# Kernel optimization log

Measured on AMD Instinct MI355X. Metric: run time of the kernel, lower is better.

Reference implementation:

```python
"""Hybrid bidirectional encoder layer (Hymba-style parallel head groups), applied with shared
weights to two request batches.

Inputs:
  x_prompt (BATCH, SEQ, D_MODEL), x_sample (DEC_BATCH, DEC_SEQ, D_MODEL), plus layer weights
  stacked along a leading DEPTH axis.
Outputs:
  (y_prompt (BATCH, SEQ, D_MODEL), y_sample (DEC_BATCH, DEC_SEQ, D_MODEL))

Per layer:
  h = RMSNorm(x); one combined input projection -> [q | k | v | conformer GLU input]
  group A: windowed (+-128) grouped-query attention, QK-norm, ALiBi, learned per-head sink,
           computed in banded 128-query blocks against 384-key bands
  group B: Conformer conv module: GLU -> depthwise conv (31, centred) -> LayerNorm -> swish
  x += concat(A, B) @ W_out   (W_out rows of group B act as the Conformer final pointwise projection)
  x += W_down( silu(dwconv3(h2 W_gate)) * (h2 W_up) ),  h2 = RMSNorm(x)
"""
import jax, jax.numpy as jnp
from jax import lax
import numpy as np

D_MODEL = 1024
BATCH = 8
SEQ = 2048
DEPTH = 1
DEC_BATCH = 2
DEC_SEQ = 8192

HEAD_DIM = 64
N_HEADS = 8
N_KV_HEADS = 2
ATTN_W = N_HEADS * HEAD_DIM
KV_W = N_KV_HEADS * HEAD_DIM
CONV_W = D_MODEL - ATTN_W
CONV_K = 31
WINDOW = 128
BLOCK = 128
D_FF = 2816
FFN_CONV_K = 3
IN_W = ATTN_W + 2 * KV_W + 2 * CONV_W
NEG_INF = -1e30


def _rms(x, g, eps=1e-6):
    xf = x.astype(jnp.float32)
    y = xf * lax.rsqrt(jnp.mean(xf * xf, axis=-1, keepdims=True) + eps)
    return (y * g.astype(jnp.float32)).astype(x.dtype)


def _layernorm(x, g, b, eps=1e-5):
    xf = x.astype(jnp.float32)
    mu = jnp.mean(xf, axis=-1, keepdims=True)
    var = jnp.mean(jnp.square(xf - mu), axis=-1, keepdims=True)
    y = (xf - mu) * lax.rsqrt(var + eps)
    return (y * g.astype(jnp.float32) + b.astype(jnp.float32)).astype(x.dtype)


def _dwconv(x, w, b):
    K, C = w.shape
    y = lax.conv_general_dilated(
        x, w[:, None, :].astype(x.dtype), window_strides=(1,),
        padding=[(K // 2, K // 2)], dimension_numbers=("NWC", "WIO", "NWC"),
        feature_group_count=C)
    return y + b.astype(x.dtype)


def _alibi_slopes(n):
    return jnp.asarray(np.array([2.0 ** (-8.0 * (h + 1) / n) for h in range(n)], dtype=np.float32))


def _window_attention(q, k, v, sink):
    B, T, H, hd = q.shape
    KVH = k.shape[2]
    G = H // KVH
    nb = T // BLOCK
    qb = q.reshape(B, nb, BLOCK, KVH, G, hd).astype(jnp.float32)

    def band(t):
        tb = t.reshape(B, nb, BLOCK, KVH, hd)
        tp = jnp.pad(tb, ((0, 0), (1, 1), (0, 0), (0, 0), (0, 0)))
        return jnp.concatenate([tp[:, :-2], tp[:, 1:-1], tp[:, 2:]], axis=2)

    kb = band(k).astype(jnp.float32)
    vb = band(v)
    s = jnp.einsum("bnqkgd,bnskd->bnkgqs", qb, kb) * (hd ** -0.5)

    blk = jnp.arange(nb)[:, None]
    qpos = blk * BLOCK + jnp.arange(BLOCK)[None, :]
    kpos = (blk - 1) * BLOCK + jnp.arange(3 * BLOCK)[None, :]
    dist = jnp.abs(qpos[:, :, None] - kpos[:, None, :])
    valid = (dist <= WINDOW) & (kpos[:, None, :] >= 0) & (kpos[:, None, :] < T)
    slopes = _alibi_slopes(H).reshape(KVH, G)
    bias = -slopes[None, :, :, None, None] * dist[:, None, None].astype(jnp.float32)
    s = jnp.where(valid[:, None, None], s + bias[None], NEG_INF)

    sink_col = jnp.broadcast_to(sink.astype(jnp.float32).reshape(1, 1, KVH, G, 1, 1), s.shape[:-1] + (1,))
    p = jax.nn.softmax(jnp.concatenate([s, sink_col], axis=-1), axis=-1)[..., :-1]
    o = jnp.einsum("bnkgqs,bnskd->bnqkgd", p.astype(v.dtype), vb)
    return o.reshape(B, T, H * hd)


def _layer(x, norm1_g, w_in, q_norm_g, k_norm_g, attn_sink, conv_dw_w, conv_dw_b,
           conv_ln_g, conv_ln_b, w_out, norm2_g, ffn_w_gate, ffn_w_up, ffn_dw_w,
           ffn_dw_b, ffn_w_down):
    B, T, _ = x.shape
    h = _rms(x, norm1_g)
    proj = h @ w_in
    q, k, v, c = jnp.split(proj, [ATTN_W, ATTN_W + KV_W, ATTN_W + 2 * KV_W], axis=-1)
    q = _rms(q.reshape(B, T, N_HEADS, HEAD_DIM), q_norm_g)
    k = _rms(k.reshape(B, T, N_KV_HEADS, HEAD_DIM), k_norm_g)
    v = v.reshape(B, T, N_KV_HEADS, HEAD_DIM)
    attn = _window_attention(q, k, v, attn_sink)
    a, gate = jnp.split(c, 2, axis=-1)
    u = a * jax.nn.sigmoid(gate)
    u = _dwconv(u, conv_dw_w, conv_dw_b)
    u = jax.nn.silu(_layernorm(u, conv_ln_g, conv_ln_b))
    x = x + jnp.concatenate([attn, u], axis=-1) @ w_out
    h2 = _rms(x, norm2_g)
    g = jax.nn.silu(_dwconv(h2 @ ffn_w_gate, ffn_dw_w, ffn_dw_b))
    x = x + (g * (h2 @ ffn_w_up)) @ ffn_w_down
    return x


def _trunk(x, norm1_g, w_in, q_norm_g, k_norm_g, attn_sink, conv_dw_w, conv_dw_b,
           conv_ln_g, conv_ln_b, w_out, norm2_g, ffn_w_gate, ffn_w_up, ffn_dw_w,
           ffn_dw_b, ffn_w_down):
    for l in range(DEPTH):
        x = _layer(x, norm1_g[l], w_in[l], q_norm_g[l], k_norm_g[l], attn_sink[l],
                   conv_dw_w[l], conv_dw_b[l], conv_ln_g[l], conv_ln_b[l], w_out[l],
                   norm2_g[l], ffn_w_gate[l], ffn_w_up[l], ffn_dw_w[l], ffn_dw_b[l],
                   ffn_w_down[l])
    return x


def setup_inputs(seed: int = 0) -> dict:
    key = jax.random.key(seed)
    ks = jax.random.split(key, 20)
    f32 = jnp.float32
    nrm = lambda k, shape, s: jax.random.normal(k, shape, dtype=f32) * s
    L = DEPTH
    return {
        "x_prompt": nrm(ks[0], (BATCH, SEQ, D_MODEL), 1.0),
        "x_sample": nrm(ks[1], (DEC_BATCH, DEC_SEQ, D_MODEL), 1.0),
        "norm1_g": 1.0 + nrm(ks[2], (L, D_MODEL), 0.02),
        "w_in": nrm(ks[3], (L, D_MODEL, IN_W), D_MODEL ** -0.5),
        "q_norm_g": 1.0 + nrm(ks[4], (L, HEAD_DIM), 0.02),
        "k_norm_g": 1.0 + nrm(ks[5], (L, HEAD_DIM), 0.02),
        "attn_sink": nrm(ks[6], (L, N_HEADS), 0.5),
        "conv_dw_w": nrm(ks[7], (L, CONV_K, CONV_W), CONV_K ** -0.5),
        "conv_dw_b": nrm(ks[8], (L, CONV_W), 0.02),
        "conv_ln_g": 1.0 + nrm(ks[9], (L, CONV_W), 0.02),
        "conv_ln_b": nrm(ks[10], (L, CONV_W), 0.02),
        "w_out": nrm(ks[11], (L, D_MODEL, D_MODEL), D_MODEL ** -0.5),
        "norm2_g": 1.0 + nrm(ks[12], (L, D_MODEL), 0.02),
        "ffn_w_gate": nrm(ks[13], (L, D_MODEL, D_FF), D_MODEL ** -0.5),
        "ffn_w_up": nrm(ks[14], (L, D_MODEL, D_FF), D_MODEL ** -0.5),
        "ffn_dw_w": nrm(ks[15], (L, FFN_CONV_K, D_FF), FFN_CONV_K ** -0.5),
        "ffn_dw_b": nrm(ks[16], (L, D_FF), 0.02),
        "ffn_w_down": nrm(ks[17], (L, D_FF, D_MODEL), D_FF ** -0.5),
    }


def reference(x_prompt, x_sample, norm1_g, w_in, q_norm_g, k_norm_g, attn_sink, conv_dw_w,
              conv_dw_b, conv_ln_g, conv_ln_b, w_out, norm2_g, ffn_w_gate, ffn_w_up,
              ffn_dw_w, ffn_dw_b, ffn_w_down):
    y_prompt = _trunk(x_prompt, norm1_g, w_in, q_norm_g, k_norm_g, attn_sink, conv_dw_w,
                      conv_dw_b, conv_ln_g, conv_ln_b, w_out, norm2_g, ffn_w_gate, ffn_w_up,
                      ffn_dw_w, ffn_dw_b, ffn_w_down)
    y_sample = _trunk(x_sample, norm1_g, w_in, q_norm_g, k_norm_g, attn_sink, conv_dw_w,
                      conv_dw_b, conv_ln_g, conv_ln_b, w_out, norm2_g, ffn_w_gate, ffn_w_up,
                      ffn_dw_w, ffn_dw_b, ffn_w_down)
    return (y_prompt, y_sample)
```

## Files before the change

### kernel.hip

```cpp
#include <hip/hip_runtime.h>
#include <hip/hip_cooperative_groups.h>
#include <cstdio>
#include <cstdint>
namespace cg = cooperative_groups;
namespace pg8 {
#define PG8_LAS __attribute__((address_space(3)))
typedef unsigned short bf16_t;
typedef short bf16x8 __attribute__((ext_vector_type(8)));
typedef float f32x4 __attribute__((ext_vector_type(4)));
typedef unsigned u32x4 __attribute__((ext_vector_type(4)));
constexpr int BM = 256, BK = 64, HALF = 128, HTB = HALF * BK * 2  , STAGE_BYTES = 8 * HTB, NXCD = 8, WGM = 8;

__host__ __device__ __forceinline__ int lds_byte(int r, int c) { const int st = (r >> 4) * 2 + (c >> 5), rr = r & 15, cc = c & 31, ob = rr * 64 + cc * 2; return st * 1024 + (ob ^ (((ob >> 9) & 1) << 5)); }
__host__ __device__ __forceinline__ void stage_rc(int b, int& R, int& C) { const int st = b / 1024, sb = b % 1024, swz = sb ^ (((sb >> 9) & 1) << 5); R = (st >> 1) * 16 + swz / 64; C = (st & 1) * 32 + (swz % 64) / 2; }
__host__ __device__ __forceinline__ int perm32(int rho) { const int n = rho >> 4, i = rho & 15; return 8 * (i >> 2) + 4 * n + (i & 3); }

struct Unit { int pm, pn; };
struct Gemm { const bf16_t* A; const bf16_t* Bt; int M, N, K; };

struct StaticOrder {
    int nM, nN, nwg, G, c;
    __host__ __device__ void init(int M, int N, int G_, int c_) { nM = M / BM; nN = N / BM; nwg = nM * nN; G = G_; c = c_; }
    __host__ __device__ bool next(int i, Unit& u) const {
        const long L = (long)i * G + c; if (L >= nwg) return false;
        int wgid = (int)L; { const int q = nwg / NXCD, r = nwg % NXCD, xcd = wgid % NXCD, off = wgid / NXCD; wgid = (xcd < r ? xcd * (q + 1) : r * (q + 1) + (xcd - r) * q) + off; }
        const int nig = WGM * nN, gid = wgid / nig, fm = gid * WGM, gsz = (nM - fm) < WGM ? (nM - fm) : WGM;
        u.pm = fm + ((wgid % nig) % gsz); u.pn = (wgid % nig) / gsz; return true;
    }
    __device__ __forceinline__ void a_ready(const Unit&) const {}
    __device__ __forceinline__ void done(const Unit&) const {}
};

__device__ __forceinline__ unsigned cvt_pk_bf16(float lo, float hi) { unsigned r; asm volatile("v_cvt_pk_bf16_f32 %0, %1, %2" : "=v"(r) : "v"(lo), "v"(hi)); return r; }
typedef float f32x2 __attribute__((ext_vector_type(2)));
constexpr int M_TOK = 32768, DM = 1024, M_PROMPT = 16384, T_PROMPT = 2048, T_SAMPLE = 8192, DFF = 2816;
constexpr float LOG2E = 1.4426950408889634f;
constexpr float QSCALE = 0.125f * LOG2E;
__device__ __forceinline__ void seq_bounds(int row, int& s0, int& s1) {
    if (row < M_PROMPT) { s0 = row & ~(T_PROMPT - 1); s1 = s0 + T_PROMPT; }
    else { s0 = M_PROMPT + ((row - M_PROMPT) & ~(T_SAMPLE - 1)); s1 = s0 + T_SAMPLE; }
}
__device__ __forceinline__ float fast_sigmoid(float v) { return __builtin_amdgcn_rcpf(1.0f + __builtin_amdgcn_exp2f(-LOG2E * v)); }
__device__ __forceinline__ float fast_silu(float v) { return v * fast_sigmoid(v); }

struct EpiInProj {
    static constexpr bool PERM = true, AFTER_DRAIN = false;
    bf16_t* Q; bf16_t* Kb; bf16_t* VT; bf16_t* U; const float* gq; const float* gk;
// ... 47 lines not shown
                                vt[(size_t)(d0 + 2) * M_TOK + row] = (bf16_t)(p23 & 0xffffu); vt[(size_t)(d0 + 3) * M_TOK + row] = (bf16_t)(p23 >> 16);
                            }
                    }
            }
        } else {
            bf16_t* dst = U + (size_t)(u.pn - 3) * 128 + 32 * wc + 8 * fq;
#pragma unroll
            for (int ai = 0; ai < 2; ++ai)
#pragma unroll
                for (int m = 0; m < 4; ++m) {
                    f32x4 o[2];
#pragma unroll
                    for (int n = 0; n < 2; ++n) { const f32x4 a = acc[ai][0][m][n], g = acc[ai][1][m][n];
#pragma unroll
                        for (int j = 0; j < 4; ++j) o[n][j] = a[j] * fast_sigmoid(g[j]); }
                    u32x4 w; w.x = cvt_pk_bf16(o[0][0], o[0][1]); w.y = cvt_pk_bf16(o[0][2], o[0][3]); w.z = cvt_pk_bf16(o[1][0], o[1][1]); w.w = cvt_pk_bf16(o[1][2], o[1][3]);
                    *(u32x4*)(dst + (size_t)(row0 + ai * HALF + m * 16) * 512) = w;
                }
        }
    }
};

struct EpiOutProj {
    static constexpr bool PERM = false, AFTER_DRAIN = false;
    const float* xp; const float* xs; float* out; bf16_t* x1b; float* ssq; PG8_LAS float* red;
    __device__ __forceinline__ void operator()(f32x4 (&acc)[2][2][4][2], const Unit& u, int wr, int wc, int fr, int fq) const {
        asm volatile("" : "+v"(fr), "+v"(fq));
        const int row0 = u.pm * BM + wr * 64 + fr, col0 = u.pn * BM + wc * 32 + 4 * fq;
        const float* xb = (u.pm * BM < M_PROMPT) ? xp : (xs - (size_t)M_PROMPT * DM);
#pragma unroll
        for (int ai = 0; ai < 2; ++ai)
#pragma unroll
            for (int m = 0; m < 4; ++m) {
                const int row = row0 + ai * HALF + m * 16; const size_t ro = (size_t)row * DM + col0; float s = 0.f;
#pragma unroll
                for (int bj = 0; bj < 2; ++bj)
#pragma unroll
                    for (int n = 0; n < 2; ++n) {
                        const f32x4 v = acc[ai][bj][m][n] + *(const f32x4*)(xb + ro + bj * HALF + n * 16);
                        *(f32x4*)(out + ro + bj * HALF + n * 16) = v;
                        s += (v[0] * v[0] + v[1] * v[1]) + (v[2] * v[2] + v[3] * v[3]);
                        uint2 w; w.x = cvt_pk_bf16(v[0], v[1]); w.y = cvt_pk_bf16(v[2], v[3]);
                        *(uint2*)(x1b + ro + bj * HALF + n * 16) = w;
                    }
                s += __shfl_xor(s, 16); s += __shfl_xor(s, 32);
                if (fq == 0) red[(ai * HALF + wr * 64 + m * 16 + fr) * 4 + wc] = s;
            }
        __syncthreads();
        const int t = threadIdx.x;
        if (t < 256) { const f32x4 v = *(const PG8_LAS f32x4*)(red + t * 4); ssq[(size_t)(u.pm * BM + t) * 4 + u.pn] = (v[0] + v[1]) + (v[2] + v[3]); }
    }
};

struct EpiGateUp {
    static constexpr bool PERM = true, AFTER_DRAIN = false;
    bf16_t* act; float* ge; float* ue; const float* ssq; const float* cw; const float* cb; int ncols, chbase;
    __device__ __forceinline__ void operator()(f32x4 (&acc)[2][2][4][2], const Unit& u, int wr, int wc, int fr, int fq) const {
        asm volatile("" : "+v"(fr), "+v"(fq));
        const int lane = fr + 16 * fq;
        const int ch0 = u.pn * 128 + 32 * wc + 8 * fq;
        const int lprev = (lane & 48) | ((fr + 15) & 15), lnext = (lane & 48) | ((fr + 1) & 15);
#pragma unroll
        for (int ai = 0; ai < 2; ++ai) {
            const int crow0 = u.pm * BM + ai * HALF + wr * 64;
            const int chunk = crow0 >> 6;
#pragma unroll
            for (int m = 0; m < 4; ++m) {
                const f32x4 a = *(const f32x4*)(ssq + (size_t)(crow0 + m * 16 + fr) * 4);
                const float t = (a[0] + a[1]) + (a[2] + a[3]);
                const float rstd = __builtin_amdgcn_rsqf(t * (1.0f / 1024.0f) + 1e-6f);
#pragma unroll
                for (int n = 0; n < 2; ++n) { acc[ai][0][m][n] *= rstd; acc[ai][1][m][n] *= rstd; }
            }
            if (fr < 2) {
                float* g = ge + ((size_t)chunk * 4 + fr) * ncols + ch0;
                *(f32x4*)g = acc[ai][0][0][0]; *(f32x4*)(g + 4) = acc[ai][0][0][1];
                if (fr == 0) { float* q = ue + ((size_t)chunk * 2) * ncols + ch0; *(f32x4*)q = acc[ai][1][0][0]; *(f32x4*)(q + 4) = acc[ai][1][0][1]; }
            }
            if (fr >= 14) {
// ... 16 lines not shown
#pragma unroll
                    for (int m = 0; m < 4; ++m) { R[m] = __shfl(acc[ai][0][m][n][j], lprev); L[m] = __shfl(acc[ai][0][m][n][j], lnext); }
#pragma unroll
                    for (int m = 0; m < 4; ++m) {
                        const float pv = (m > 0 && fr == 0) ? R[m > 0 ? m - 1 : 0] : R[m];
                        const float nx = (m < 3 && fr == 15) ? L[m < 3 ? m + 1 : 3] : L[m];
                        const float cv = bb[j] + w0[j] * pv + w1[j] * acc[ai][0][m][n][j] + w2[j] * nx;
                        o[m][j] = fast_silu(cv) * acc[ai][1][m][n][j];
                    }
                }
#pragma unroll
                for (int m = 0; m < 4; ++m) {
                    const bool edge = (m == 0 && fr == 0) || (m == 3 && fr == 15);
                    if (!edge) { uint2 w; w.x = cvt_pk_bf16(o[m][0], o[m][1]); w.y = cvt_pk_bf16(o[m][2], o[m][3]);
                        *(uint2*)(act + (size_t)(crow0 + m * 16 + fr) * ncols + ch0 + 4 * n) = w; }
                }
                __builtin_amdgcn_sched_barrier(0);
            }
        }
    }
};

struct EpiDown {
    static constexpr bool PERM = false, AFTER_DRAIN = false;
    float* out;
    __device__ __forceinline__ void operator()(f32x4 (&acc)[2][2][4][2], const Unit& u, int wr, int wc, int fr, int fq) const {
        asm volatile("" : "+v"(fr), "+v"(fq));
        const int row0 = u.pm * BM + wr * 64 + fr, col0 = u.pn * BM + wc * 32 + 4 * fq;
#pragma unroll
        for (int ai = 0; ai < 2; ++ai)
#pragma unroll
            for (int m = 0; m < 4; ++m) { float* rowp = out + (size_t)(row0 + ai * HALF + m * 16) * DM + col0;
#pragma unroll
                for (int bj = 0; bj < 2; ++bj)
#pragma unroll
                    for (int n = 0; n < 2; ++n) { f32x4* p = (f32x4*)(rowp + bj * HALF + n * 16); *p = *p + acc[ai][bj][m][n]; } }
    }
};
template <class Epi, class Sched, bool ALIGN_EPI = false, bool SP2 = false>
__device__ __forceinline__ void gemm_phase(PG8_LAS unsigned char* lds, const Gemm g, const Sched& S, const Epi& E) {
    const int tid = threadIdx.x, wid = __builtin_amdgcn_readfirstlane(tid >> 6), lane = tid & 63, wr = wid >> 2, wc = wid & 3, fr = lane & 15, fq = lane >> 4;
    const int K = g.K, nt = K / BK;
    unsigned voffA[2], voffB[2];
#pragma unroll
    for (int i = 0; i < 2; ++i) { int R, C; stage_rc(tid * 16 + i * 8192, R, C); const int Rb = Epi::PERM ? ((R & ~31) + perm32(R & 31)) : R;
        voffA[i] = (unsigned)(R * K + C) * 2u; voffB[i] = (unsigned)(Rb * K + C) * 2u; }
    const size_t kstep = (size_t)(BK * 2);
    const size_t hstep = (size_t)HALF * K * 2;
    const size_t tstep = 2 * hstep;
    const unsigned ldsw = (unsigned)wid * 1024u;
    const int aoff = lds_byte(wr * 64 + fr, fq * 8), boff = lds_byte(wc * 32 + fr, fq * 8);
#define PG8_SA(b, h) (((b) * 2 + (h)) * HTB)
#define PG8_SB(b, h) ((4 + (b) * 2 + (h)) * HTB)
#define PG8_STAGE(bufoff, gbase, voff) do { _Pragma("unroll") for (int _i = 0; _i < 2; ++_i) \
        __builtin_amdgcn_global_load_lds((const unsigned*)((const char*)(gbase) + (voff)[_i]), (PG8_LAS unsigned*)(lds + (bufoff) + ldsw + _i * 8192), 16, 0, 0); } while (0)
#define PG8_LDA(dst, b, h) do { _Pragma("unroll") for (int m = 0; m < 4; ++m) _Pragma("unroll") for (int k = 0; k < 2; ++k) dst[m][k] = *(const PG8_LAS bf16x8*)(lds + PG8_SA(b, h) + aoff + m * 2048 + k * 1024); } while (0)
#define PG8_LDB(dst, b, h) do { _Pragma("unroll") for (int n = 0; n < 2; ++n) _Pragma("unroll") for (int k = 0; k < 2; ++k) dst[n][k] = *(const PG8_LAS bf16x8*)(lds + PG8_SB(b, h) + boff + n * 2048 + k * 1024); } while (0)
#define PG8_MMA(ai, bj, At, Bt) do { __builtin_amdgcn_s_setprio(1); _Pragma("unroll") for (int m = 0; m < 4; ++m) _Pragma("unroll") for (int n = 0; n < 2; ++n) _Pragma("unroll") for (int k = 0; k < 2; ++k) \
        acc[ai][bj][m][n] = __builtin_amdgcn_mfma_f32_16x16x32_bf16(Bt[n][k], At[m][k], acc[ai][bj][m][n], 0, 0, 0); __builtin_amdgcn_s_setprio(0); } while (0)
// ... 87 lines not shown
#undef PG8_SB
#undef PG8_STAGE
#undef PG8_LDA
#undef PG8_LDB
#undef PG8_MMA
#undef PG8_WAIT_V
#undef PG8_WAIT_L
#undef PG8_BAR
#undef PG8_SCHED
}
}
#define LAS __attribute__((address_space(3)))
typedef unsigned short bf16;
typedef unsigned v4u __attribute__((ext_vector_type(4)));
typedef unsigned v2u __attribute__((ext_vector_type(2)));
typedef float f32x4 __attribute__((ext_vector_type(4)));
typedef float f32x16 __attribute__((ext_vector_type(16)));
typedef short bf16x8 __attribute__((ext_vector_type(8)));
typedef short s16x4 __attribute__((ext_vector_type(4)));
using pg8::cvt_pk_bf16; using pg8::M_TOK; using pg8::DM; using pg8::M_PROMPT; using pg8::DFF; using pg8::LOG2E; using pg8::seq_bounds; using pg8::fast_silu; using pg8::fast_sigmoid;
constexpr int NWAVES = 8, NTHR = 512;
constexpr int LDS_BYTES = 147456;
constexpr size_t MiB = 1u << 20;
constexpr size_t WS_WIN = 0, WS_WO = 4 * MiB, WS_WGU = 6 * MiB, WS_WDA = 17 * MiB, WS_WDB = 20 * MiB, WS_SSQ = 23 * MiB, WS_GE = 25 * MiB, WS_UE = 37 * MiB;
constexpr size_t WS_BAR = 22 * MiB + 768 * 1024, BAR_BYTES = 16384;
constexpr size_t WS_H = 43 * MiB;
constexpr size_t WS_Q = 107 * MiB, WS_K = 139 * MiB, WS_VT = 147 * MiB, WS_U = 155 * MiB;
constexpr size_t WS_X1B = 192 * MiB, WS_END = 256 * MiB;
constexpr int NA = 1536, NB = 1280;

__device__ __forceinline__ float wave_sum(float v) {
#pragma unroll
    for (int o = 1; o < 64; o <<= 1) v += __shfl_xor(v, o);
    return v;
}
__device__ __forceinline__ float wave_max(float v) {
#pragma unroll
    for (int o = 1; o < 64; o <<= 1) v = fmaxf(v, __shfl_xor(v, o));
    return v;
}
__device__ __forceinline__ void transpose_item(const float* W, int N, int k0, int n0, bf16* dst, int dpitch, const float* kscale, LAS float* scr, int lane) {
#pragma unroll 8
    for (int i = 0; i < 32; ++i) { const int kk = 2 * i + (lane >> 5); float v = W[(size_t)(k0 + kk) * N + n0 + (lane & 31)]; if (kscale) v *= kscale[k0 + kk]; scr[kk * 33 + (lane & 31)] = v; }
    asm volatile("s_waitcnt lgkmcnt(0)" ::: "memory");
    const int c = lane & 7;
#pragma unroll
    for (int j = 0; j < 4; ++j) { const int n = (lane >> 3) + 8 * j; const LAS float* s = scr + (8 * c) * 33 + n;
        v4u o; o.x = cvt_pk_bf16(s[0 * 33], s[1 * 33]); o.y = cvt_pk_bf16(s[2 * 33], s[3 * 33]); o.z = cvt_pk_bf16(s[4 * 33], s[5 * 33]); o.w = cvt_pk_bf16(s[6 * 33], s[7 * 33]);
        *(v4u*)(dst + (size_t)n * dpitch + 8 * c) = o; }
    asm volatile("s_waitcnt lgkmcnt(0)" ::: "memory");
}

struct Args {
    const float *xp, *xs, *norm1_g, *w_in, *q_norm_g, *k_norm_g, *attn_sink, *conv_dw_w, *conv_dw_b, *conv_ln_g, *conv_ln_b, *w_out, *norm2_g, *w_gate, *w_up, *ffn_dw_w, *ffn_dw_b, *w_down;
    float* out; unsigned char* ws; int ph_lo, ph_hi;
};

__device__ __forceinline__ void phase0(const Args& A, LAS unsigned char* lds, int gw, int NGW, int wave, int lane) {
    unsigned char* ws = A.ws;
    LAS float* scr = (LAS float*)(lds + wave * 16384);
    constexpr int I_IN = 16 * 56, I_O = 16 * 32, I_G = 16 * 88, I_D = 44 * 32;
    constexpr int NITEMS = I_IN + I_O + 2 * I_G + I_D;
    for (int it = gw; it < NITEMS; it += NGW) {
        int r = it;
        if (r < I_IN) {
            const int kb = r / 56, nb = r % 56, n0 = 32 * nb; int drow;
            if (n0 < 768) { const int pn = n0 >> 8, wc = (n0 >> 6) & 3, bj = (n0 >> 5) & 1; drow = 256 * pn + 128 * bj + 32 * wc; }
            else if (n0 < 1280) { const int ch = n0 - 768; drow = 256 * (3 + (ch >> 7)) + (ch & 127); }
            else { const int ch = n0 - 1280; drow = 256 * (3 + (ch >> 7)) + 128 + (ch & 127); }
            transpose_item(A.w_in, 1792, 64 * kb, n0, (bf16*)(ws + WS_WIN) + (size_t)drow * 1024 + 64 * kb, 1024, nullptr, scr, lane); continue; }
        r -= I_IN;
        if (r < I_O) { const int kb = r / 32, nb = r % 32; transpose_item(A.w_out, 1024, 64 * kb, 32 * nb, (bf16*)(ws + WS_WO) + (size_t)(32 * nb) * 1024 + 64 * kb, 1024, nullptr, scr, lane); continue; }
        r -= I_O;
        if (r < 2 * I_G) { const int up = r >= I_G; if (up) r -= I_G; const int kb = r / 88, nb = r % 88, ch = 32 * nb; const int drow = 256 * (ch >> 7) + 128 * up + (ch & 127);
            transpose_item(up ? A.w_up : A.w_gate, DFF, 64 * kb, ch, (bf16*)(ws + WS_WGU) + (size_t)drow * 1024 + 64 * kb, 1024, A.norm2_g, scr, lane); continue; }
        r -= 2 * I_G;
        { const int kb = r / 32, nb = r % 32, k0 = 64 * kb;
          if (k0 < NA) transpose_item(A.w_down, 1024, k0, 32 * nb, (bf16*)(ws + WS_WDA) + (size_t)(32 * nb) * NA + k0, NA, nullptr, scr, lane);
          else transpose_item(A.w_down, 1024, k0, 32 * nb, (bf16*)(ws + WS_WDB) + (size_t)(32 * nb) * NB + (k0 - NA), NB, nullptr, scr, lane); }
    }
    f32x4 g[4];
#pragma unroll
    for (int j = 0; j < 4; ++j) g[j] = ((const f32x4*)A.norm1_g)[lane + 64 * j];
    bf16* H = (bf16*)(ws + WS_H);
    for (int m = gw; m < M_TOK; m += NGW) {
        const float* xrow = (m < M_PROMPT) ? A.xp + (size_t)m * DM : A.xs + (size_t)(m - M_PROMPT) * DM;
        f32x4 v[4]; float s = 0.f;
#pragma unroll
        for (int j = 0; j < 4; ++j) { v[j] = ((const f32x4*)xrow)[lane + 64 * j]; s += (v[j][0] * v[j][0] + v[j][1] * v[j][1]) + (v[j][2] * v[j][2] + v[j][3] * v[j][3]); }
        const float rs = __builtin_amdgcn_rsqf(wave_sum(s) * (1.0f / DM) + 1e-6f);
        uint2* o8 = (uint2*)(H + (size_t)m * DM) + lane;
#pragma unroll
        for (int j = 0; j < 4; ++j) { const f32x4 y = v[j] * rs * g[j]; uint2 w; w.x = cvt_pk_bf16(y[0], y[1]); w.y = cvt_pk_bf16(y[2], y[3]); o8[64 * j] = w; }
    }
}

constexpr int KP = 144, VP = 776;
constexpr int LDS_KOFF = 0, LDS_VOFF = 384 * KP;
__device__ __forceinline__ void attn_item(const Args& A, LAS unsigned char* lds, int item, int tid, int wave, int lane, float bound) {
    const bf16* Q = (const bf16*)(A.ws + WS_Q); const bf16* Kg = (const bf16*)(A.ws + WS_K); const bf16* VT = (const bf16*)(A.ws + WS_VT); bf16* MIX = (bf16*)(A.ws + WS_H);
    const int blk = item >> 1, kvh = item & 1, q0 = blk * 128, band0 = q0 - 128;
    int s0, s1; seq_bounds(q0, s0, s1);
// ... 96 lines not shown
#pragma unroll
                for (int t = 0; t < 8; ++t) { const int j = ii - t; if (j >= 0 && j <= 30) { res[t][0] += w[j][0] * x0; res[t][1] += w[j][1] * x1; } } } }
            __builtin_amdgcn_sched_barrier(0);
        }
#pragma unroll
        for (int t = 0; t < 8; ++t) {
            const float a0 = res[t][0], a1 = res[t][1];
            const float s1v = wave_sum(a0 + a1), s2v = wave_sum(a0 * a0 + a1 * a1);
            if (lane == 0) { ST[((8 * tg + t) * 4 + (wave & 3)) * 2] = s1v; ST[((8 * tg + t) * 4 + (wave & 3)) * 2 + 1] = s2v; }
        }
        __syncthreads();
#pragma unroll
        for (int t = 0; t < 8; ++t) {
            const LAS f32x4* sp = (const LAS f32x4*)(ST + (8 * tg + t) * 8); const f32x4 a = sp[0], b = sp[1];
            const float mean = ((a[0] + a[2]) + (b[0] + b[2])) * (1.0f / 512.0f), ex2 = ((a[1] + a[3]) + (b[1] + b[3])) * (1.0f / 512.0f);
            const float rstd = __builtin_amdgcn_rsqf(fmaxf(ex2 - mean * mean, 0.f) + 1e-5f);
            const float y0 = (res[t][0] - mean) * rstd * lg.x + lb.x, y1 = (res[t][1] - mean) * rstd * lg.y + lb.y;
            *(unsigned*)(MIX + (size_t)(t0 + 8 * tg + t) * DM + 512 + 2 * cp) = cvt_pk_bf16(fast_silu(y0), fast_silu(y1));
        }
    }
    __syncthreads();
}

__device__ __forceinline__ void fix_edges(const Args& A, int ncols, int chbase, int gtid, int gthreads) {
    const float* ge = (const float*)(A.ws + WS_GE); const float* ue = (const float*)(A.ws + WS_UE); bf16* act = (bf16*)(A.ws + WS_H);
    const int ng = ncols >> 2, total = 512 * 2 * ng;
    for (int idx = gtid; idx < total; idx += gthreads) {
        const int cg4 = idx % ng, rw = idx / ng, which = rw & 1, chunk = rw >> 1, col = 4 * cg4;
        const int row = 64 * chunk + (which ? 63 : 0); int s0, s1; seq_bounds(row, s0, s1);
        const f32x4 zero = {0.f, 0.f, 0.f, 0.f};
        f32x4 pv, cur, nx, up;
        if (which == 0) { pv = (row == s0) ? zero : *(const f32x4*)(ge + ((size_t)(chunk - 1) * 4 + 3) * ncols + col); cur = *(const f32x4*)(ge + ((size_t)chunk * 4 + 0) * ncols + col); nx = *(const f32x4*)(ge + ((size_t)chunk * 4 + 1) * ncols + col); up = *(const f32x4*)(ue + ((size_t)chunk * 2) * ncols + col); }
        else { pv = *(const f32x4*)(ge + ((size_t)chunk * 4 + 2) * ncols + col); cur = *(const f32x4*)(ge + ((size_t)chunk * 4 + 3) * ncols + col); nx = (row + 1 == s1) ? zero : *(const f32x4*)(ge + ((size_t)(chunk + 1) * 4 + 0) * ncols + col); up = *(const f32x4*)(ue + ((size_t)chunk * 2 + 1) * ncols + col); }
        const int gc = chbase + col;
        const f32x4 w0 = *(const f32x4*)(A.ffn_dw_w + gc), w1 = *(const f32x4*)(A.ffn_dw_w + DFF + gc), w2 = *(const f32x4*)(A.ffn_dw_w + 2 * DFF + gc), bb = *(const f32x4*)(A.ffn_dw_b + gc);
        float o[4];
#pragma unroll
        for (int j = 0; j < 4; ++j) { const float cv = bb[j] + w0[j] * pv[j] + w1[j] * cur[j] + w2[j] * nx[j]; o[j] = fast_silu(cv) * up[j]; }
        uint2 w; w.x = cvt_pk_bf16(o[0], o[1]); w.y = cvt_pk_bf16(o[2], o[3]);
        *(uint2*)(act + (size_t)row * ncols + col) = w;
    }
}

#define XB_TMO      128
#define XB_XCNT(j)  (256  + 64 * (j))
#define XB_XSUB(j)  (1280 + 64 * (j))
#define XB_XGEN(j)  (2304 + 64 * (j))
#define XB_TOP      3328
// ... 46 lines not shown
            asm volatile("s_waitcnt vmcnt(0)" ::: "memory");
            const unsigned og = xb_add(&bar[XB_TOP], 1u);
            const unsigned tg = og / nx;
            if (og + 1u == (tg + 1u) * nx) xb_add(&bar[XB_TOPGEN], 1u);
            else XB_SPIN(xb_ld(&bar[XB_TOPGEN]) == tg, bar);
            __builtin_amdgcn_fence(__ATOMIC_ACQUIRE, "agent");
            xb_add(&bar[XB_XGEN(b.x)], 1u);
            asm volatile("s_waitcnt vmcnt(0)" ::: "memory");
        } else {
            XB_SPIN(xb_ld(&bar[XB_XGEN(b.x)]) == gen, bar);
            __builtin_amdgcn_fence(__ATOMIC_ACQUIRE, "agent");
            asm volatile("s_waitcnt vmcnt(0)" ::: "memory");
        }
    }
    __syncthreads();
}
__global__ void __launch_bounds__(NTHR, 2) hymba_fwd(Args A) {
    extern __shared__ __attribute__((aligned(16))) unsigned char lds_raw[];
    LAS unsigned char* lds = (LAS unsigned char*)lds_raw;
    cg::grid_group grid = cg::this_grid();
    const int tid = threadIdx.x, lane = tid & 63, wave = __builtin_amdgcn_readfirstlane(tid >> 6);
    const int G = gridDim.x, bx = blockIdx.x;
    const int gw = bx * NWAVES + wave, NGW = G * NWAVES;
    unsigned char* ws = A.ws;
    const int lo = A.ph_lo, hi = A.ph_hi;
    volatile LAS unsigned* xb_st = (volatile LAS unsigned*)(lds + 131072 + 8192);
    if (tid < 4) xb_st[tid] = 0u;
    __syncthreads();
    const XcdBarrier xbar = xcd_barrier_post((unsigned*)(ws + WS_BAR), xb_st);
    if (lo > 1000) grid.sync();
#ifndef PMASK
#define PMASK 0x3ff
#endif
#define IN(k) (((PMASK >> (k)) & 1) && lo <= (k) && (k) < hi)
#ifndef REPMASK
#define REPMASK 0
#endif
#ifndef XSYNC
#define XSYNC 0
#endif
#define REPS(k) (((REPMASK >> (k)) & 1) ? 2 : 1)
#define SEAM(k) do { if (IN(k) && IN((k) + 1)) { xcd_barrier(xbar); if ((k) == 0) for (int xs_ = 0; xs_ < XSYNC; ++xs_) xcd_barrier(xbar); } } while (0)
    if (IN(0)) for (int rep = 0; rep < REPS(0); ++rep) phase0(A, lds, gw, NGW, wave, lane);
    SEAM(0);
    if (IN(1)) for (int rep = 0; rep < REPS(1); ++rep) {
        pg8::Gemm g{(const pg8::bf16_t*)(ws + WS_H), (const pg8::bf16_t*)(ws + WS_WIN), M_TOK, 1792, 1024}; pg8::StaticOrder S; S.init(M_TOK, 1792, G, bx);
        pg8::EpiInProj E{(pg8::bf16_t*)(ws + WS_Q), (pg8::bf16_t*)(ws + WS_K), (pg8::bf16_t*)(ws + WS_VT), (pg8::bf16_t*)(ws + WS_U), A.q_norm_g, A.k_norm_g};
        pg8::gemm_phase<pg8::EpiInProj, pg8::StaticOrder, true, true>(lds, g, S, E);
    }
    SEAM(1);
    if (IN(2)) for (int rep = 0; rep < REPS(2); ++rep) {
        const float gqm = wave_max(fabsf(A.q_norm_g[lane])), gkm = wave_max(fabsf(A.k_norm_g[lane]));
        const float bound = 8.0f * gqm * gkm;
#ifndef NO_ATTN
        for (int it = bx; it < 512; it += G) attn_item(A, lds, it, tid, wave, lane, bound);
#endif
#ifndef NO_CONV
        {
            const int cp = tid & 255;
            float w[31][2];
#pragma unroll
            for (int j = 0; j < 31; ++j) { const float2 t = *(const float2*)(A.conv_dw_w + j * 512 + 2 * cp); w[j][0] = t.x; w[j][1] = t.y; }
            const float2 bias = *(const float2*)(A.conv_dw_b + 2 * cp), lg = *(const float2*)(A.conv_ln_g + 2 * cp), lb = *(const float2*)(A.conv_ln_b + 2 * cp);
#pragma unroll 1
            for (int it = bx; it < 512; it += G) conv_item(A, lds, it, tid, wave, lane, w, bias, lg, lb);
        }
#endif
    }
    SEAM(2);
    if (IN(3)) for (int rep = 0; rep < REPS(3); ++rep) {
        pg8::Gemm g{(const pg8::bf16_t*)(ws + WS_H), (const pg8::bf16_t*)(ws + WS_WO), M_TOK, 1024, 1024}; pg8::StaticOrder S; S.init(M_TOK, 1024, G, bx);
        pg8::EpiOutProj E{A.xp, A.xs, A.out, (pg8::bf16_t*)(ws + WS_X1B), (float*)(ws + WS_SSQ), (LAS float*)(lds + 131072)};
        pg8::gemm_phase<pg8::EpiOutProj, pg8::StaticOrder, true, true>(lds, g, S, E);
    }
    SEAM(3);
#pragma unroll
    for (int part = 0; part < 2; ++part) {
        const int ncols = part ? NB : NA, chbase = part ? NA : 0, pb = 4 + 3 * part;
        if (IN(pb)) for (int rep = 0; rep < REPS(4); ++rep) {
            pg8::Gemm g{(const pg8::bf16_t*)(ws + WS_X1B), (const pg8::bf16_t*)(ws + WS_WGU) + (size_t)(2 * chbase) * 1024, M_TOK, 2 * ncols, 1024}; pg8::StaticOrder S; S.init(M_TOK, 2 * ncols, G, bx);
            pg8::EpiGateUp E{(pg8::bf16_t*)(ws + WS_H), (float*)(ws + WS_GE), (float*)(ws + WS_UE), (const float*)(ws + WS_SSQ), A.ffn_dw_w, A.ffn_dw_b, ncols, chbase};
            pg8::gemm_phase<pg8::EpiGateUp, pg8::StaticOrder, true, true>(lds, g, S, E);
        }
        SEAM(pb);
        if (IN(pb + 1)) for (int rep = 0; rep < REPS(5); ++rep) fix_edges(A, ncols, chbase, bx * NTHR + tid, G * NTHR);
        SEAM(pb + 1);
        if (IN(pb + 2)) {
            pg8::Gemm g{(const pg8::bf16_t*)(ws + WS_H), (const pg8::bf16_t*)(ws + (part ? WS_WDB : WS_WDA)), M_TOK, 1024, ncols}; pg8::StaticOrder S; S.init(M_TOK, 1024, G, bx);
            pg8::EpiDown E{A.out};
            pg8::gemm_phase<pg8::EpiDown, pg8::StaticOrder, true, true>(lds, g, S, E);
        }
        SEAM(pb + 2);
    }
#undef IN
#undef SEAM
}

#ifndef N_LAUNCH_PER_PHASE
#define N_LAUNCH_PER_PHASE 0
#endif
extern "C" void kernel_launch(void* const* d_in, const int* in_sizes, int n_in, void* d_out, int out_size, void* d_ws, size_t ws_size, hipStream_t stream) {
    static int grid = 0;
    if (grid == 0) {
        if (n_in != 18 || out_size != M_TOK * DM || ws_size < WS_END) { fprintf(stderr, "kernel_launch: unexpected shapes (n_in %d out %d ws %zu)\n", n_in, out_size, ws_size); grid = -1; return; }
        int dev = 0, cus = 0, per_cu = 0;
        hipGetDevice(&dev); hipDeviceGetAttribute(&cus, hipDeviceAttributeMultiprocessorCount, dev);
        if (hipFuncSetAttribute((const void*)hymba_fwd, hipFuncAttributeMaxDynamicSharedMemorySize, LDS_BYTES) != hipSuccess) { fprintf(stderr, "kernel_launch: hipFuncSetAttribute failed\n"); grid = -1; return; }
        if (hipOccupancyMaxActiveBlocksPerMultiprocessor(&per_cu, (const void*)hymba_fwd, NTHR, LDS_BYTES) != hipSuccess || per_cu < 1) { fprintf(stderr, "kernel_launch: occupancy query says %d\n", per_cu); per_cu = 1; }
        (void)hipGetLastError();
        grid = cus * 1;
    }
    if (grid < 0) return;
    if (hipMemsetAsync((char*)d_ws + WS_BAR, 0, BAR_BYTES, stream) != hipSuccess) { fprintf(stderr, "kernel_launch: memset failed\n"); return; }
    Args a{};
    const float** slots = (const float**)&a;
    for (int i = 0; i < 18; ++i) slots[i] = (const float*)d_in[i];
    a.out = (float*)d_out; a.ws = (unsigned char*)d_ws;
#if N_LAUNCH_PER_PHASE
    for (int p = 0; p < 10; ++p) { a.ph_lo = p; a.ph_hi = p + 1; hipLaunchKernelGGL(hymba_fwd, dim3(grid), dim3(NTHR), LDS_BYTES, stream, a); }
#else
    a.ph_lo = 0; a.ph_hi = 10;
    void* args[] = {&a};
    hipError_t e = hipLaunchCooperativeKernel((const void*)hymba_fwd, dim3(grid), dim3(NTHR), args, LDS_BYTES, stream);
    if (e != hipSuccess) fprintf(stderr, "cooperative launch failed: %s (grid %d)\n", hipGetErrorString(e), grid);
#endif
}
```

Before: 1.052 ms.

## Merge split FFN into single pass, stage residual delta in bf16, reuse output buffer as scratch

The out-projection epilogue no longer writes the fp32 residual to the output. It stores the attention/conv delta as bf16 and writes x1 in bf16 into the output buffer, which is reused as scratch for the gate/up weights and edge tensors. The FFN that used to run in two column parts (1536+1280) becomes one gate/up GEMM over all 2816 channels, one fix_edges pass and one down GEMM whose epilogue rebuilds x + delta + acc. This removes the fp32 output round trip and the extra phases and barriers, cutting from 10 phases to 7. The trade-offs are a larger workspace footprint per phase and some precision loss from rounding the intermediate delta to bf16.

```diff
diff --git a/kernel.hip b/kernel.hip
--- a/kernel.hip
+++ b/kernel.hip
@@ -19,10 +19,10 @@
 struct Gemm { const bf16_t* A; const bf16_t* Bt; int M, N, K; };
 
 struct StaticOrder {
-    int nM, nN, nwg, G, c;
+    int nM, nN, nwg, G, c, rep = 1;
     __host__ __device__ void init(int M, int N, int G_, int c_) { nM = M / BM; nN = N / BM; nwg = nM * nN; G = G_; c = c_; }
     __host__ __device__ bool next(int i, Unit& u) const {
-        const long L = (long)i * G + c; if (L >= nwg) return false;
+        const int rounds = (nwg - c + G - 1) / G; if (i >= rep * rounds) return false; const long L = (long)(i % rounds) * G + c;
         int wgid = (int)L; { const int q = nwg / NXCD, r = nwg % NXCD, xcd = wgid % NXCD, off = wgid / NXCD; wgid = (xcd < r ? xcd * (q + 1) : r * (q + 1) + (xcd - r) * q) + off; }
         const int nig = WGM * nN, gid = wgid / nig, fm = gid * WGM, gsz = (nM - fm) < WGM ? (nM - fm) : WGM;
         u.pm = fm + ((wgid % nig) % gsz); u.pn = (wgid % nig) / gsz; return true;
@@ -116,11 +116,11 @@
 };
 
 struct EpiOutProj {
-    static constexpr bool PERM = false, AFTER_DRAIN = false;
-    const float* xp; const float* xs; float* out; bf16_t* x1b; float* ssq; PG8_LAS float* red;
+    static constexpr bool PERM = true, AFTER_DRAIN = false;
+    const float* xp; const float* xs; bf16_t* delta; bf16_t* x1b; float* ssq; PG8_LAS float* red;
     __device__ __forceinline__ void operator()(f32x4 (&acc)[2][2][4][2], const Unit& u, int wr, int wc, int fr, int fq) const {
         asm volatile("" : "+v"(fr), "+v"(fq));
-        const int row0 = u.pm * BM + wr * 64 + fr, col0 = u.pn * BM + wc * 32 + 4 * fq;
+        const int row0 = u.pm * BM + wr * 64 + fr, col0 = u.pn * BM + wc * 32 + 8 * fq;
         const float* xb = (u.pm * BM < M_PROMPT) ? xp : (xs - (size_t)M_PROMPT * DM);
 #pragma unroll
         for (int ai = 0; ai < 2; ++ai)
@@ -128,15 +128,15 @@
             for (int m = 0; m < 4; ++m) {
                 const int row = row0 + ai * HALF + m * 16; const size_t ro = (size_t)row * DM + col0; float s = 0.f;
 #pragma unroll
-                for (int bj = 0; bj < 2; ++bj)
-#pragma unroll
-                    for (int n = 0; n < 2; ++n) {
-                        const f32x4 v = acc[ai][bj][m][n] + *(const f32x4*)(xb + ro + bj * HALF + n * 16);
-                        *(f32x4*)(out + ro + bj * HALF + n * 16) = v;
-                        s += (v[0] * v[0] + v[1] * v[1]) + (v[2] * v[2] + v[3] * v[3]);
-                        uint2 w; w.x = cvt_pk_bf16(v[0], v[1]); w.y = cvt_pk_bf16(v[2], v[3]);
-                        *(uint2*)(x1b + ro + bj * HALF + n * 16) = w;
-                    }
+                for (int bj = 0; bj < 2; ++bj) {
+                    const f32x4 a0 = acc[ai][bj][m][0], a1 = acc[ai][bj][m][1];
+                    const f32x4 v0 = a0 + *(const f32x4*)(xb + ro + bj * HALF), v1 = a1 + *(const f32x4*)(xb + ro + bj * HALF + 4);
+                    s += ((v0[0] * v0[0] + v0[1] * v0[1]) + (v0[2] * v0[2] + v0[3] * v0[3])) + ((v1[0] * v1[0] + v1[1] * v1[1]) + (v1[2] * v1[2] + v1[3] * v1[3]));
+                    u32x4 w; w.x = cvt_pk_bf16(a0[0], a0[1]); w.y = cvt_pk_bf16(a0[2], a0[3]); w.z = cvt_pk_bf16(a1[0], a1[1]); w.w = cvt_pk_bf16(a1[2], a1[3]);
+                    *(u32x4*)(delta + ro + bj * HALF) = w;
+                    u32x4 y; y.x = cvt_pk_bf16(v0[0], v0[1]); y.y = cvt_pk_bf16(v0[2], v0[3]); y.z = cvt_pk_bf16(v1[0], v1[1]); y.w = cvt_pk_bf16(v1[2], v1[3]);
+                    *(u32x4*)(x1b + ro + bj * HALF) = y;
+                }
                 s += __shfl_xor(s, 16); s += __shfl_xor(s, 32);
                 if (fq == 0) red[(ai * HALF + wr * 64 + m * 16 + fr) * 4 + wc] = s;
             }
@@ -148,7 +148,8 @@
 
 struct EpiGateUp {
     static constexpr bool PERM = true, AFTER_DRAIN = false;
-    bf16_t* act; float* ge; float* ue; const float* ssq; const float* cw; const float* cb; int ncols, chbase;
+    bf16_t* act; float* ge; float* ue; const float* ssq; const float* cw; const float* cb;
+    static constexpr int ncols = DFF, chbase = 0;
     __device__ __forceinline__ void operator()(f32x4 (&acc)[2][2][4][2], const Unit& u, int wr, int wc, int fr, int fq) const {
         asm volatile("" : "+v"(fr), "+v"(fq));
         const int lane = fr + 16 * fq;
@@ -211,19 +212,26 @@
 };
 
 struct EpiDown {
-    static constexpr bool PERM = false, AFTER_DRAIN = false;
-    float* out;
+    static constexpr bool PERM = true, AFTER_DRAIN = false;
+    const float* xp; const float* xs; const bf16_t* delta; float* out;
     __device__ __forceinline__ void operator()(f32x4 (&acc)[2][2][4][2], const Unit& u, int wr, int wc, int fr, int fq) const {
         asm volatile("" : "+v"(fr), "+v"(fq));
-        const int row0 = u.pm * BM + wr * 64 + fr, col0 = u.pn * BM + wc * 32 + 4 * fq;
+        const int row0 = u.pm * BM + wr * 64 + fr, col0 = u.pn * BM + wc * 32 + 8 * fq;
+        const float* xb = (u.pm * BM < M_PROMPT) ? xp : (xs - (size_t)M_PROMPT * DM);
 #pragma unroll
         for (int ai = 0; ai < 2; ++ai)
 #pragma unroll
-            for (int m = 0; m < 4; ++m) { float* rowp = out + (size_t)(row0 + ai * HALF + m * 16) * DM + col0;
-#pragma unroll
-                for (int bj = 0; bj < 2; ++bj)
-#pragma unroll
-                    for (int n = 0; n < 2; ++n) { f32x4* p = (f32x4*)(rowp + bj * HALF + n * 16); *p = *p + acc[ai][bj][m][n]; } }
+            for (int m = 0; m < 4; ++m) { const size_t ro = (size_t)(row0 + ai * HALF + m * 16) * DM + col0;
+#pragma unroll
+                for (int bj = 0; bj < 2; ++bj) {
+                    const u32x4 d = *(const u32x4*)(delta + ro + bj * HALF);
+                    const f32x4 x0 = *(const f32x4*)(xb + ro + bj * HALF), x1 = *(const f32x4*)(xb + ro + bj * HALF + 4);
+                    f32x4 d0, d1;
+                    d0[0] = __uint_as_float(d.x << 16); d0[1] = __uint_as_float(d.x & 0xffff0000u); d0[2] = __uint_as_float(d.y << 16); d0[3] = __uint_as_float(d.y & 0xffff0000u);
+                    d1[0] = __uint_as_float(d.z << 16); d1[1] = __uint_as_float(d.z & 0xffff0000u); d1[2] = __uint_as_float(d.w << 16); d1[3] = __uint_as_float(d.w & 0xffff0000u);
+                    *(f32x4*)(out + ro + bj * HALF) = (x0 + d0) + acc[ai][bj][m][0];
+                    *(f32x4*)(out + ro + bj * HALF + 4) = (x1 + d1) + acc[ai][bj][m][1];
+                } }
     }
 };
 template <class Epi, class Sched, bool ALIGN_EPI = false, bool SP2 = false>
@@ -357,12 +365,12 @@
 constexpr int NWAVES = 8, NTHR = 512;
 constexpr int LDS_BYTES = 147456;
 constexpr size_t MiB = 1u << 20;
-constexpr size_t WS_WIN = 0, WS_WO = 4 * MiB, WS_WGU = 6 * MiB, WS_WDA = 17 * MiB, WS_WDB = 20 * MiB, WS_SSQ = 23 * MiB, WS_GE = 25 * MiB, WS_UE = 37 * MiB;
-constexpr size_t WS_BAR = 22 * MiB + 768 * 1024, BAR_BYTES = 16384;
-constexpr size_t WS_H = 43 * MiB;
-constexpr size_t WS_Q = 107 * MiB, WS_K = 139 * MiB, WS_VT = 147 * MiB, WS_U = 155 * MiB;
-constexpr size_t WS_X1B = 192 * MiB, WS_END = 256 * MiB;
-constexpr int NA = 1536, NB = 1280;
+constexpr size_t WS_WIN = 0, WS_WO = 4 * MiB, WS_WD = 6 * MiB, WS_SSQ = 12 * MiB, WS_BAR = 12 * MiB + 512 * 1024, BAR_BYTES = 16384;
+constexpr size_t WS_H = 16 * MiB;
+constexpr size_t WS_Q = 80 * MiB, WS_K = 112 * MiB, WS_VT = 120 * MiB, WS_U = 128 * MiB;
+constexpr size_t WS_ACT = 16 * MiB;
+constexpr size_t WS_DELTA = 192 * MiB, WS_END = 256 * MiB;
+constexpr size_t DO_X1B = 0, DO_WGU = 64 * MiB, DO_GE = 76 * MiB, DO_UE = 99 * MiB;
 
 __device__ __forceinline__ float wave_sum(float v) {
 #pragma unroll
@@ -408,11 +416,10 @@
         if (r < I_O) { const int kb = r / 32, nb = r % 32; transpose_item(A.w_out, 1024, 64 * kb, 32 * nb, (bf16*)(ws + WS_WO) + (size_t)(32 * nb) * 1024 + 64 * kb, 1024, nullptr, scr, lane); continue; }
         r -= I_O;
         if (r < 2 * I_G) { const int up = r >= I_G; if (up) r -= I_G; const int kb = r / 88, nb = r % 88, ch = 32 * nb; const int drow = 256 * (ch >> 7) + 128 * up + (ch & 127);
-            transpose_item(up ? A.w_up : A.w_gate, DFF, 64 * kb, ch, (bf16*)(ws + WS_WGU) + (size_t)drow * 1024 + 64 * kb, 1024, A.norm2_g, scr, lane); continue; }
+            transpose_item(up ? A.w_up : A.w_gate, DFF, 64 * kb, ch, (bf16*)((unsigned char*)A.out + DO_WGU) + (size_t)drow * 1024 + 64 * kb, 1024, A.norm2_g, scr, lane); continue; }
         r -= 2 * I_G;
         { const int kb = r / 32, nb = r % 32, k0 = 64 * kb;
-          if (k0 < NA) transpose_item(A.w_down, 1024, k0, 32 * nb, (bf16*)(ws + WS_WDA) + (size_t)(32 * nb) * NA + k0, NA, nullptr, scr, lane);
-          else transpose_item(A.w_down, 1024, k0, 32 * nb, (bf16*)(ws + WS_WDB) + (size_t)(32 * nb) * NB + (k0 - NA), NB, nullptr, scr, lane); }
+          transpose_item(A.w_down, 1024, k0, 32 * nb, (bf16*)(ws + WS_WD) + (size_t)(32 * nb) * DFF + k0, DFF, nullptr, scr, lane); }
     }
     f32x4 g[4];
 #pragma unroll
@@ -555,8 +562,9 @@
     __syncthreads();
 }
 
-__device__ __forceinline__ void fix_edges(const Args& A, int ncols, int chbase, int gtid, int gthreads) {
-    const float* ge = (const float*)(A.ws + WS_GE); const float* ue = (const float*)(A.ws + WS_UE); bf16* act = (bf16*)(A.ws + WS_H);
+__device__ __forceinline__ void fix_edges(const Args& A, int gtid, int gthreads) {
+    constexpr int ncols = DFF, chbase = 0;
+    const float* ge = (const float*)((unsigned char*)A.out + DO_GE); const float* ue = (const float*)((unsigned char*)A.out + DO_UE); bf16* act = (bf16*)(A.ws + WS_ACT);
     const int ng = ncols >> 2, total = 512 * 2 * ng;
     for (int idx = gtid; idx < total; idx += gthreads) {
         const int cg4 = idx % ng, rw = idx / ng, which = rw & 1, chunk = rw >> 1, col = 4 * cg4;
@@ -649,7 +657,7 @@
     const int tid = threadIdx.x, lane = tid & 63, wave = __builtin_amdgcn_readfirstlane(tid >> 6);
     const int G = gridDim.x, bx = blockIdx.x;
     const int gw = bx * NWAVES + wave, NGW = G * NWAVES;
-    unsigned char* ws = A.ws;
+    unsigned char* ws = A.ws; unsigned char* dob = (unsigned char*)A.out;
     const int lo = A.ph_lo, hi = A.ph_hi;
     volatile LAS unsigned* xb_st = (volatile LAS unsigned*)(lds + 131072 + 8192);
     if (tid < 4) xb_st[tid] = 0u;
@@ -657,7 +665,7 @@
     const XcdBarrier xbar = xcd_barrier_post((unsigned*)(ws + WS_BAR), xb_st);
     if (lo > 1000) grid.sync();
 #ifndef PMASK
-#define PMASK 0x3ff
+#define PMASK 0x7f
 #endif
 #define IN(k) (((PMASK >> (k)) & 1) && lo <= (k) && (k) < hi)
 #ifndef REPMASK
@@ -670,17 +678,17 @@
 #define SEAM(k) do { if (IN(k) && IN((k) + 1)) { xcd_barrier(xbar); if ((k) == 0) for (int xs_ = 0; xs_ < XSYNC; ++xs_) xcd_barrier(xbar); } } while (0)
     if (IN(0)) for (int rep = 0; rep < REPS(0); ++rep) phase0(A, lds, gw, NGW, wave, lane);
     SEAM(0);
-    if (IN(1)) for (int rep = 0; rep < REPS(1); ++rep) {
-        pg8::Gemm g{(const pg8::bf16_t*)(ws + WS_H), (const pg8::bf16_t*)(ws + WS_WIN), M_TOK, 1792, 1024}; pg8::StaticOrder S; S.init(M_TOK, 1792, G, bx);
+    if (IN(1)) {
+        pg8::Gemm g{(const pg8::bf16_t*)(ws + WS_H), (const pg8::bf16_t*)(ws + WS_WIN), M_TOK, 1792, 1024}; pg8::StaticOrder S; S.init(M_TOK, 1792, G, bx); S.rep = REPS(1);
         pg8::EpiInProj E{(pg8::bf16_t*)(ws + WS_Q), (pg8::bf16_t*)(ws + WS_K), (pg8::bf16_t*)(ws + WS_VT), (pg8::bf16_t*)(ws + WS_U), A.q_norm_g, A.k_norm_g};
         pg8::gemm_phase<pg8::EpiInProj, pg8::StaticOrder, true, true>(lds, g, S, E);
     }
     SEAM(1);
-    if (IN(2)) for (int rep = 0; rep < REPS(2); ++rep) {
+    if (IN(2)) {
         const float gqm = wave_max(fabsf(A.q_norm_g[lane])), gkm = wave_max(fabsf(A.k_norm_g[lane]));
         const float bound = 8.0f * gqm * gkm;
 #ifndef NO_ATTN
-        for (int it = bx; it < 512; it += G) attn_item(A, lds, it, tid, wave, lane, bound);
+        for (int it = bx; it < 512 * REPS(2); it += G) attn_item(A, lds, it & 511, tid, wave, lane, bound);
 #endif
 #ifndef NO_CONV
         {
@@ -690,34 +698,29 @@
             for (int j = 0; j < 31; ++j) { const float2 t = *(const float2*)(A.conv_dw_w + j * 512 + 2 * cp); w[j][0] = t.x; w[j][1] = t.y; }
             const float2 bias = *(const float2*)(A.conv_dw_b + 2 * cp), lg = *(const float2*)(A.conv_ln_g + 2 * cp), lb = *(const float2*)(A.conv_ln_b + 2 * cp);
 #pragma unroll 1
-            for (int it = bx; it < 512; it += G) conv_item(A, lds, it, tid, wave, lane, w, bias, lg, lb);
+            for (int it = bx; it < 512 * REPS(2); it += G) conv_item(A, lds, it & 511, tid, wave, lane, w, bias, lg, lb);
         }
 #endif
     }
     SEAM(2);
-    if (IN(3)) for (int rep = 0; rep < REPS(3); ++rep) {
-        pg8::Gemm g{(const pg8::bf16_t*)(ws + WS_H), (const pg8::bf16_t*)(ws + WS_WO), M_TOK, 1024, 1024}; pg8::StaticOrder S; S.init(M_TOK, 1024, G, bx);
-        pg8::EpiOutProj E{A.xp, A.xs, A.out, (pg8::bf16_t*)(ws + WS_X1B), (float*)(ws + WS_SSQ), (LAS float*)(lds + 131072)};
+    if (IN(3)) {
+        pg8::Gemm g{(const pg8::bf16_t*)(ws + WS_H), (const pg8::bf16_t*)(ws + WS_WO), M_TOK, 1024, 1024}; pg8::StaticOrder S; S.init(M_TOK, 1024, G, bx); S.rep = REPS(3);
+        pg8::EpiOutProj E{A.xp, A.xs, (pg8::bf16_t*)(ws + WS_DELTA), (pg8::bf16_t*)(dob + DO_X1B), (float*)(ws + WS_SSQ), (LAS float*)(lds + 131072)};
         pg8::gemm_phase<pg8::EpiOutProj, pg8::StaticOrder, true, true>(lds, g, S, E);
     }
     SEAM(3);
-#pragma unroll
-    for (int part = 0; part < 2; ++part) {
-        const int ncols = part ? NB : NA, chbase = part ? NA : 0, pb = 4 + 3 * part;
-        if (IN(pb)) for (int rep = 0; rep < REPS(4); ++rep) {
-            pg8::Gemm g{(const pg8::bf16_t*)(ws + WS_X1B), (const pg8::bf16_t*)(ws + WS_WGU) + (size_t)(2 * chbase) * 1024, M_TOK, 2 * ncols, 1024}; pg8::StaticOrder S; S.init(M_TOK, 2 * ncols, G, bx);
-            pg8::EpiGateUp E{(pg8::bf16_t*)(ws + WS_H), (float*)(ws + WS_GE), (float*)(ws + WS_UE), (const float*)(ws + WS_SSQ), A.ffn_dw_w, A.ffn_dw_b, ncols, chbase};
-            pg8::gemm_phase<pg8::EpiGateUp, pg8::StaticOrder, true, true>(lds, g, S, E);
-        }
-        SEAM(pb);
-        if (IN(pb + 1)) for (int rep = 0; rep < REPS(5); ++rep) fix_edges(A, ncols, chbase, bx * NTHR + tid, G * NTHR);
-        SEAM(pb + 1);
-        if (IN(pb + 2)) {
-            pg8::Gemm g{(const pg8::bf16_t*)(ws + WS_H), (const pg8::bf16_t*)(ws + (part ? WS_WDB : WS_WDA)), M_TOK, 1024, ncols}; pg8::StaticOrder S; S.init(M_TOK, 1024, G, bx);
-            pg8::EpiDown E{A.out};
-            pg8::gemm_phase<pg8::EpiDown, pg8::StaticOrder, true, true>(lds, g, S, E);
-        }
-        SEAM(pb + 2);
+    if (IN(4)) {
+        pg8::Gemm g{(const pg8::bf16_t*)(dob + DO_X1B), (const pg8::bf16_t*)(dob + DO_WGU), M_TOK, 2 * DFF, 1024}; pg8::StaticOrder S; S.init(M_TOK, 2 * DFF, G, bx); S.rep = REPS(4);
+        pg8::EpiGateUp E{(pg8::bf16_t*)(ws + WS_ACT), (float*)(dob + DO_GE), (float*)(dob + DO_UE), (const float*)(ws + WS_SSQ), A.ffn_dw_w, A.ffn_dw_b};
+        pg8::gemm_phase<pg8::EpiGateUp, pg8::StaticOrder, true, true>(lds, g, S, E);
+    }
+    SEAM(4);
+    if (IN(5)) for (int rep = 0; rep < REPS(5); ++rep) fix_edges(A, bx * NTHR + tid, G * NTHR);
+    SEAM(5);
+    if (IN(6)) {
+        pg8::Gemm g{(const pg8::bf16_t*)(ws + WS_ACT), (const pg8::bf16_t*)(ws + WS_WD), M_TOK, 1024, DFF}; pg8::StaticOrder S; S.init(M_TOK, 1024, G, bx);
+        pg8::EpiDown E{A.xp, A.xs, (const pg8::bf16_t*)(ws + WS_DELTA), A.out};
+        pg8::gemm_phase<pg8::EpiDown, pg8::StaticOrder, true, true>(lds, g, S, E);
     }
 #undef IN
 #undef SEAM
@@ -744,9 +747,9 @@
     for (int i = 0; i < 18; ++i) slots[i] = (const float*)d_in[i];
     a.out = (float*)d_out; a.ws = (unsigned char*)d_ws;
 #if N_LAUNCH_PER_PHASE
-    for (int p = 0; p < 10; ++p) { a.ph_lo = p; a.ph_hi = p + 1; hipLaunchKernelGGL(hymba_fwd, dim3(grid), dim3(NTHR), LDS_BYTES, stream, a); }
+    for (int p = 0; p < 7; ++p) { a.ph_lo = p; a.ph_hi = p + 1; hipLaunchKernelGGL(hymba_fwd, dim3(grid), dim3(NTHR), LDS_BYTES, stream, a); }
 #else
-    a.ph_lo = 0; a.ph_hi = 10;
+    a.ph_lo = 0; a.ph_hi = 7;
     void* args[] = {&a};
     hipError_t e = hipLaunchCooperativeKernel((const void*)hymba_fwd, dim3(grid), dim3(NTHR), args, LDS_BYTES, stream);
     if (e != hipSuccess) fprintf(stderr, "cooperative launch failed: %s (grid %d)\n", hipGetErrorString(e), grid);
```

Result: faster. 960.0 us (-8.8%).
